# Kernel tuning notes

Hardware: AMD Instinct MI355X
Metric: run time of the kernel (lower is better)

The kernel has to match this reference:

```python
"""Two-layer hybrid streaming-encoder trunk.

Layer 0 (even): HGRN2 gated linear recurrence (mixer A) and Griffin RG-LRU (mixer B) run as
parallel head groups behind ONE combined input projection; each branch is Mamba-style widened
with its own SiLU gate path; the gated branch outputs are concatenated into ONE output projection.
Layer 1 (odd): Mamba-2 SSD mixer (grouped heads, causal depthwise conv on x/B/C, chunked scan,
SiLU gate + gated RMSNorm). Pre-RMSNorm before every layer, plain residual adds, final RMSNorm.
All mixers are causal per frame (hence chunk-causal with CHUNK = 64).

Input  x: (BATCH, SEQ, D_MODEL) float32
Output  : (BATCH, SEQ, D_MODEL) float32
"""
import jax, jax.numpy as jnp
from jax import lax
import numpy as np

D_MODEL = 4096
BATCH = 2
SEQ = 8192
DEPTH = 2

CHUNK = 64
EPS = 1e-6
CONV_W = 4
HG_DK = 128
HG_DV = 128
HG_HEADS = D_MODEL // HG_DK
HG_WIDTH = HG_HEADS * HG_DK
LRU_WIDTH = D_MODEL
LRU_BLOCK = 128
LRU_BLOCKS = LRU_WIDTH // LRU_BLOCK
LRU_C = 8.0
EVEN_IN = 4 * HG_WIDTH + 2 * LRU_WIDTH
EVEN_MIX = HG_WIDTH + LRU_WIDTH
SSD_INNER = 2 * D_MODEL
SSD_HEADDIM = 64
SSD_HEADS = SSD_INNER // SSD_HEADDIM
SSD_GROUPS = 8
SSD_HPG = SSD_HEADS // SSD_GROUPS
SSD_STATE = 128
SSD_CONV_DIM = SSD_INNER + 2 * SSD_GROUPS * SSD_STATE
ODD_IN = SSD_INNER + SSD_CONV_DIM + SSD_HEADS
N_EVEN = (DEPTH + 1) // 2
N_ODD = DEPTH // 2


def rmsnorm(x, w):
    xf = x.astype(jnp.float32)
    y = xf * lax.rsqrt(jnp.mean(xf * xf, axis=-1, keepdims=True) + EPS)
    return y * w.astype(jnp.float32)


def causal_conv(x, w, b):
    k_w = w.shape[0]
    s = x.shape[1]
    xp = jnp.pad(x, ((0, 0), (k_w - 1, 0), (0, 0)))
    out = b.astype(jnp.float32) + xp[:, 0:s] * w[0]
    for k in range(1, k_w):
        out = out + xp[:, k:k + s] * w[k]
    return out


def hgrn2(q_pre, f_pre, i_val, lb):
    bsz, s, _ = q_pre.shape
    n = s // CHUNK
    q = jax.nn.silu(q_pre.astype(jnp.float32))
    z = f_pre.astype(jnp.float32)
    lb = lb.astype(jnp.float32)
    logf = jnp.logaddexp(jnp.log(lb), jnp.log1p(-lb) + jax.nn.log_sigmoid(z))
    k = (1.0 - lb) * jax.nn.sigmoid(-z)

    def heads(t, d):
        return t.reshape(bsz, n, CHUNK, HG_HEADS, d).transpose(0, 3, 1, 2, 4)

    q, k, logf = heads(q, HG_DK), heads(k, HG_DK), heads(logf, HG_DK)
    v = heads(i_val.astype(jnp.float32), HG_DV)
    b = jnp.cumsum(logf, axis=3)
    ref = b[:, :, :, CHUNK // 2 - 1:CHUNK // 2]
    q_in = q * jnp.exp(b - ref)
    k_in = k * jnp.exp(ref - b)
    scores = jnp.einsum('bhnld,bhnsd->bhnls', q_in, k_in)
    causal = jnp.tril(jnp.ones((CHUNK, CHUNK), dtype=bool))
    scores = jnp.where(causal, scores, 0.0)
    o_intra = jnp.einsum('bhnls,bhnsv->bhnlv', scores, v)
    q_out = q * jnp.exp(b)
    k_st = k * jnp.exp(b[:, :, :, -1:] - b)
    g_last = jnp.exp(b[:, :, :, -1])

    def step(state, inp):
        qo, ks, vv, gl = inp
        o = jnp.einsum('bhld,bhdv->bhlv', qo, state)
        state = state * gl[..., None] + jnp.einsum('bhld,bhlv->bhdv', ks, vv)
        return state, o

    s0 = jnp.zeros((bsz, HG_HEADS, HG_DK, HG_DV), jnp.float32)
    xs = (jnp.moveaxis(q_out, 2, 0), jnp.moveaxis(k_st, 2, 0),
          jnp.moveaxis(v, 2, 0), jnp.moveaxis(g_last, 2, 0))
    _, o_inter = lax.scan(step, s0, xs)
    o = o_intra + jnp.moveaxis(o_inter, 0, 2)
    return o.transpose(0, 2, 3, 1, 4).reshape(bsz, s, HG_HEADS * HG_DV)


def _lin_combine(c1, c2):
    a1, b1 = c1
    a2, b2 = c2
    return a1 * a2, a2 * b1 + b2


def rglru(x, wa, ba, wx, bx, lam):
    bsz, s, _ = x.shape
    xf = x.astype(jnp.float32)
    xb = xf.reshape(bsz, s, LRU_BLOCKS, LRU_BLOCK)
    r = jax.nn.sigmoid(jnp.einsum('bsnj,njk->bsnk', xb, wa).reshape(bsz, s, LRU_WIDTH) + ba)
    ig = jax.nn.sigmoid(jnp.einsum('bsnj,njk->bsnk', xb, wx).reshape(bsz, s, LRU_WIDTH) + bx)
    log_a = -LRU_C * r * jax.nn.softplus(-lam.astype(jnp.float32))
    a = jnp.exp(log_a)
    u = jnp.sqrt(-jnp.expm1(2.0 * log_a)) * (ig * xf)
    _, h = lax.associative_scan(_lin_combine, (a, u), axis=1)
    return h


def ssd(x, dt, a_log, bm, cm, d_skip):
    bsz, s = x.shape[:2]
    n = s // CHUNK
    a = -jnp.exp(a_log.astype(jnp.float32))
    adt = (dt * a).reshape(bsz, n, CHUNK, SSD_GROUPS, SSD_HPG)
    cs = jnp.cumsum(adt, axis=2)
    xg = x.reshape(bsz, n, CHUNK, SSD_GROUPS, SSD_HPG, SSD_HEADDIM)
    xdt = xg * dt.reshape(bsz, n, CHUNK, SSD_GROUPS, SSD_HPG)[..., None]
    bc = bm.reshape(bsz, n, CHUNK, SSD_GROUPS, SSD_STATE)
    cc = cm.reshape(bsz, n, CHUNK, SSD_GROUPS, SSD_STATE)
    seg = cs[:, :, :, None] - cs[:, :, None, :]
    causal = jnp.tril(jnp.ones((CHUNK, CHUNK), dtype=bool))[:, :, None, None]
    decay = jnp.exp(jnp.where(causal, seg, -jnp.inf))
    cb = jnp.einsum('bnlgk,bnmgk->bnlmg', cc, bc)
    y_diag = jnp.einsum('bnlmgh,bnmghp->bnlghp', cb[..., None] * decay, xdt)
    dec_out = jnp.exp(cs)
    dec_st = jnp.exp(cs[:, :, -1:] - cs)
    g_last = jnp.exp(cs[:, :, -1])

    def step(state, inp):
        c_c, b_c, x_c, d_o, d_s, g_l = inp
        y = jnp.einsum('blgk,bghpk,blgh->blghp', c_c, state, d_o)
        state = state * g_l[..., None, None] + jnp.einsum('blgk,blgh,blghp->bghpk', b_c, d_s, x_c)
        return state, y

    s0 = jnp.zeros((bsz, SSD_GROUPS, SSD_HPG, SSD_HEADDIM, SSD_STATE), jnp.float32)
    xs = tuple(jnp.moveaxis(t, 1, 0) for t in (cc, bc, xdt, dec_out, dec_st, g_last))
    _, y_off = lax.scan(step, s0, xs)
    y = y_diag + jnp.moveaxis(y_off, 0, 1)
    y = y + xg * d_skip.reshape(SSD_GROUPS, SSD_HPG)[..., None]
    return y.reshape(bsz, s, SSD_INNER)


def even_layer(h, w_in, lb, a_norm_w, conv_w, conv_b, wa, ba, wx, bx, lam, w_out):
    proj = (h @ w_in).astype(jnp.float32)
    w = HG_WIDTH
    q = proj[..., 0:w]
    f = proj[..., w:2 * w]
    iv = proj[..., 2 * w:3 * w]
    g_a = proj[..., 3 * w:4 * w]
    x_b = proj[..., 4 * w:4 * w + LRU_WIDTH]
    g_b = proj[..., 4 * w + LRU_WIDTH:]
    o_a = rmsnorm(hgrn2(q, f, iv, lb), a_norm_w) * jax.nn.silu(g_a)
    o_b = rglru(causal_conv(x_b, conv_w, conv_b), wa, ba, wx, bx, lam) * jax.nn.silu(g_b)
    mix = jnp.concatenate([o_a, o_b], axis=-1).astype(h.dtype)
    return mix @ w_out


def odd_layer(h, w_in, conv_w, conv_b, dt_bias, a_log, d_skip, norm_w, w_out):
    bsz, s, _ = h.shape
    proj = (h @ w_in).astype(jnp.float32)
    z = proj[..., 0:SSD_INNER]
    xbc = proj[..., SSD_INNER:SSD_INNER + SSD_CONV_DIM]
    dt = proj[..., SSD_INNER + SSD_CONV_DIM:]
    xbc = jax.nn.silu(causal_conv(xbc, conv_w, conv_b))
    gk = SSD_GROUPS * SSD_STATE
    xs = xbc[..., 0:SSD_INNER].reshape(bsz, s, SSD_HEADS, SSD_HEADDIM)
    bm = xbc[..., SSD_INNER:SSD_INNER + gk].reshape(bsz, s, SSD_GROUPS, SSD_STATE)
    cm = xbc[..., SSD_INNER + gk:].reshape(bsz, s, SSD_GROUPS, SSD_STATE)
    dt = jax.nn.softplus(dt + dt_bias.astype(jnp.float32))
    y = ssd(xs, dt, a_log, bm, cm, d_skip.astype(jnp.float32))
    y = rmsnorm(y * jax.nn.silu(z), norm_w).astype(h.dtype)
    return y @ w_out


def setup_inputs(seed: int = 0) -> dict:
    key = jax.random.key(seed)
    ks = jax.random.split(key, 24)
    f32 = jnp.float32

    def nrm(k, shape, scale):
        return jax.random.normal(k, shape, f32) * scale

    x = jax.random.normal(ks[0], (BATCH, SEQ, D_MODEL), f32)
    norm_w = 1.0 + nrm(ks[1], (DEPTH, D_MODEL), 0.01)
    final_norm_w = 1.0 + nrm(ks[2], (D_MODEL,), 0.01)
    e_w_in = nrm(ks[3], (N_EVEN, D_MODEL, EVEN_IN), D_MODEL ** -0.5)
    lb_logits = nrm(ks[4], (DEPTH + 1, HG_WIDTH), 0.1)
    e_a_norm_w = 1.0 + nrm(ks[5], (N_EVEN, HG_WIDTH), 0.01)
    e_conv_w = nrm(ks[6], (N_EVEN, CONV_W, LRU_WIDTH), CONV_W ** -0.5)
    e_conv_b = nrm(ks[7], (N_EVEN, LRU_WIDTH), 0.01)
    e_wa = nrm(ks[8], (N_EVEN, LRU_BLOCKS, LRU_BLOCK, LRU_BLOCK), LRU_BLOCK ** -0.5)
    e_ba = nrm(ks[9], (N_EVEN, LRU_WIDTH), 0.01)
    e_wx = nrm(ks[10], (N_EVEN, LRU_BLOCKS, LRU_BLOCK, LRU_BLOCK), LRU_BLOCK ** -0.5)
    e_bx = nrm(ks[11], (N_EVEN, LRU_WIDTH), 0.01)
    a_pow = jax.random.uniform(ks[12], (N_EVEN, LRU_WIDTH), f32, 0.9, 0.999)
    a0 = a_pow ** (1.0 / LRU_C)
    e_lambda = jnp.log(a0) - jnp.log1p(-a0)
    e_w_out = nrm(ks[13], (N_EVEN, EVEN_MIX, D_MODEL), EVEN_MIX ** -0.5)
    o_w_in = nrm(ks[14], (N_ODD, D_MODEL, ODD_IN), D_MODEL ** -0.5)
    o_conv_w = nrm(ks[15], (N_ODD, CONV_W, SSD_CONV_DIM), CONV_W ** -0.5)
    o_conv_b = nrm(ks[16], (N_ODD, SSD_CONV_DIM), 0.01)
    dt0 = jnp.exp(jax.random.uniform(ks[17], (N_ODD, SSD_HEADS), f32, np.log(1e-3), np.log(1e-1)))
    o_dt_bias = dt0 + jnp.log(-jnp.expm1(-dt0))
    o_a_log = jnp.log(jax.random.uniform(ks[18], (N_ODD, SSD_HEADS), f32, 1.0, 16.0))
    o_d = 1.0 + nrm(ks[19], (N_ODD, SSD_HEADS), 0.1)
    o_norm_w = 1.0 + nrm(ks[20], (N_ODD, SSD_INNER), 0.01)
    o_w_out = nrm(ks[21], (N_ODD, SSD_INNER, D_MODEL), SSD_INNER ** -0.5)
    return {"x": x, "norm_w": norm_w, "e_w_in": e_w_in, "lb_logits": lb_logits,
            "e_a_norm_w": e_a_norm_w, "e_conv_w": e_conv_w, "e_conv_b": e_conv_b,
            "e_wa": e_wa, "e_ba": e_ba, "e_wx": e_wx, "e_bx": e_bx, "e_lambda": e_lambda,
            "e_w_out": e_w_out, "o_w_in": o_w_in, "o_conv_w": o_conv_w, "o_conv_b": o_conv_b,
            "o_dt_bias": o_dt_bias, "o_a_log": o_a_log, "o_d": o_d, "o_norm_w": o_norm_w,
            "o_w_out": o_w_out, "final_norm_w": final_norm_w}


def reference(x, norm_w, e_w_in, lb_logits, e_a_norm_w, e_conv_w, e_conv_b, e_wa, e_ba,
              e_wx, e_bx, e_lambda, e_w_out, o_w_in, o_conv_w, o_conv_b, o_dt_bias,
              o_a_log, o_d, o_norm_w, o_w_out, final_norm_w):
    lb_all = jnp.cumsum(jax.nn.softmax(lb_logits.astype(jnp.float32), axis=0), axis=0)
    h = x
    for l in range(DEPTH):
        hn = rmsnorm(h, norm_w[l]).astype(x.dtype)
        j = l // 2
        if l % 2 == 0:
            out = even_layer(hn, e_w_in[j], lb_all[l], e_a_norm_w[j], e_conv_w[j], e_conv_b[j],
                             e_wa[j], e_ba[j], e_wx[j], e_bx[j], e_lambda[j], e_w_out[j])
        else:
            out = odd_layer(hn, o_w_in[j], o_conv_w[j], o_conv_b[j], o_dt_bias[j], o_a_log[j],
                            o_d[j], o_norm_w[j], o_w_out[j])
        h = h + out.astype(x.dtype)
    return rmsnorm(h, final_norm_w).astype(x.dtype)
```

## Files before the change

kernel.hip:

```cpp
#include <hip/hip_runtime.h>
#include <cstdio>
#include <cstdint>

#ifndef MODE_MULTI
#define MODE_MULTI 0
#endif
#ifndef NAIVE_MIX0
#define NAIVE_MIX0 0
#endif
#ifndef NAIVE_MIX1
#define NAIVE_MIX1 0
#endif

#ifndef PROBE_REP
#define PROBE_REP 0
#endif

#ifndef PROBE_VAR
#define PROBE_VAR 0
#endif
#define GAS __attribute__((address_space(1)))
#define LAS __attribute__((address_space(3)))
#define DI __device__ __forceinline__
typedef unsigned short bf16;
// ... 488 lines not shown
    int tid, lane, wave;
    int vcu, G;
};

constexpr int TSTR = 144;
DI void p0_transpose_item(const float* W, int K, int N, bf16* WT, LAS uchar* scr, int item, int lane, const float* kscale = nullptr) {
    const int nblk = N / 64, kb = item / nblk, nb = item % nblk, k0 = 64 * kb, n0 = 64 * nb;
    const int q = lane >> 4, c16 = lane & 15;
    f32x4 v[16];
#pragma unroll
    for (int i = 0; i < 16; ++i) v[i] = *(const f32x4*)(W + (size_t)(k0 + 16 * q + i) * N + n0 + 4 * c16);
    if (kscale) {
#pragma unroll
        for (int i = 0; i < 16; ++i) v[i] = v[i] * kscale[k0 + 16 * q + i]; }
#pragma unroll
    for (int j = 0; j < 4; ++j) { u32x4 lo, hi;
        lo.x = pk2(v[0][j], v[1][j]); lo.y = pk2(v[2][j], v[3][j]); lo.z = pk2(v[4][j], v[5][j]); lo.w = pk2(v[6][j], v[7][j]);
        hi.x = pk2(v[8][j], v[9][j]); hi.y = pk2(v[10][j], v[11][j]); hi.z = pk2(v[12][j], v[13][j]); hi.w = pk2(v[14][j], v[15][j]);
        LAS uchar* p = scr + (4 * c16 + j) * TSTR + q * 32; *(LAS u32x4*)p = lo; *(LAS u32x4*)(p + 16) = hi; }
    asm volatile("s_waitcnt lgkmcnt(0)" ::: "memory");
    const int c = lane & 7, nr = lane >> 3;
#pragma unroll
    for (int r = 0; r < 8; ++r) { const int n = nr + 8 * r;
        *(u32x4*)(WT + (size_t)(n0 + n) * K + k0 + 8 * c) = *(const LAS u32x4*)(scr + n * TSTR + c * 16); }
    asm volatile("s_waitcnt lgkmcnt(0)" ::: "memory");
}
struct CvJob { const float* e_w_out; const float* o_w_in; const float* o_w_out; const float* kscale3; const float* kscale4; bf16 *W2, *W3, *W4; };
constexpr int CV_I2 = (K2 / 64) * (D / 64), CV_I3 = (D / 64) * (N3 / 64), CV_I4 = (K4 / 64) * (D / 64), CV_NIT = CV_I2 + CV_I3 + CV_I4;
DI void cv_decode(const CvJob& j, int idx, const float*& W, int& K, int& N, bf16*& WT, const float*& ks, int& item) {
    if (idx < CV_I2) { W = j.e_w_out; K = K2; N = D; WT = j.W2; ks = nullptr; item = idx; }
    else if (idx < CV_I2 + CV_I3) { W = j.o_w_in; K = D; N = N3; WT = j.W3; ks = j.kscale3; item = idx - CV_I2; }
    else { W = j.o_w_out; K = K4; N = D; WT = j.W4; ks = j.kscale4; item = idx - CV_I2 - CV_I3; }
}
DI void cv_issue(const CvJob& j, int idx, int lane, f32x4 (&v)[16]) {
    const float* W; int K, N, item; bf16* WT; const float* ks; cv_decode(j, idx, W, K, N, WT, ks, item);
    const int nblk = N / 64, kb = item / nblk, nb = item % nblk, k0 = 64 * kb, n0 = 64 * nb, q = lane >> 4, c16 = lane & 15;
#pragma unroll
    for (int i = 0; i < 16; ++i) v[i] = *(const f32x4*)(W + (size_t)(k0 + 16 * q + i) * N + n0 + 4 * c16);
}
DI void cv_finish(const CvJob& j, int idx, int lane, const f32x4 (&vin)[16], LAS uchar* scr) {
    const float* W; int K, N, item; bf16* WT; const float* ks; cv_decode(j, idx, W, K, N, WT, ks, item);
    const int nblk = N / 64, kb = item / nblk, nb = item % nblk, k0 = 64 * kb, n0 = 64 * nb, q = lane >> 4, c16 = lane & 15;
    f32x4 v[16], kv[4];
    if (ks) {
#pragma unroll
        for (int i = 0; i < 4; ++i) kv[i] = *(const f32x4*)(ks + k0 + 16 * q + 4 * i); }
    else {
#pragma unroll
        for (int i = 0; i < 4; ++i) kv[i] = (f32x4){1.f, 1.f, 1.f, 1.f}; }
#pragma unroll
    for (int i = 0; i < 16; ++i) v[i] = vin[i] * kv[i >> 2][i & 3];
#pragma unroll
    for (int jj = 0; jj < 4; ++jj) { u32x4 lo, hi;
        lo.x = pk2(v[0][jj], v[1][jj]); lo.y = pk2(v[2][jj], v[3][jj]); lo.z = pk2(v[4][jj], v[5][jj]); lo.w = pk2(v[6][jj], v[7][jj]);
        hi.x = pk2(v[8][jj], v[9][jj]); hi.y = pk2(v[10][jj], v[11][jj]); hi.z = pk2(v[12][jj], v[13][jj]); hi.w = pk2(v[14][jj], v[15][jj]);
        LAS uchar* p = scr + (4 * c16 + jj) * TSTR + q * 32; *(LAS u32x4*)p = lo; *(LAS u32x4*)(p + 16) = hi; }
    asm volatile("s_waitcnt lgkmcnt(0)" ::: "memory");
    const int c = lane & 7, nr = lane >> 3;
#pragma unroll
    for (int r = 0; r < 8; ++r) { const int n = nr + 8 * r;
        *(u32x4*)(WT + (size_t)(n0 + n) * K + k0 + 8 * c) = *(const LAS u32x4*)(scr + n * TSTR + c * 16); }
    asm volatile("s_waitcnt lgkmcnt(0)" ::: "memory");
}
DI void rms_row_to_bf16(const float* xrow, const float* w, bf16* orow, int lane) {
    const f32x4* xr = (const f32x4*)xrow + lane; const f32x4* wr = (const f32x4*)w + lane;
    f32x4 v[16]; float s = 0.f;
#pragma unroll
    for (int j = 0; j < 16; ++j) { v[j] = xr[64 * j]; s += (v[j].x * v[j].x + v[j].y * v[j].y) + (v[j].z * v[j].z + v[j].w * v[j].w); }
    const float rstd = __builtin_amdgcn_rsqf(wave_sum(s) * (1.f / 4096.f) + EPS);
    u32x2* o8 = (u32x2*)orow + lane;
#pragma unroll
    for (int j = 0; j < 16; ++j) { const f32x4 ww = wr[64 * j]; u32x2 p; p.x = pk2(v[j].x * rstd * ww.x, v[j].y * rstd * ww.y); p.y = pk2(v[j].z * rstd * ww.z, v[j].w * rstd * ww.w); o8[64 * j] = p; }
}
struct P0Args { const float* x; const float* norm_w; const float* e_w_in; const float* e_w_out; const float* o_w_in; const float* o_w_out; bf16 *W1, *W2, *W3, *W4, *HN; };
DI void p0_prologue(Frame& F, const P0Args& a) {
    LAS uchar* scr = F.lds + F.wave * 16384;
    const int gw = F.vcu * 8 + F.wave, NGW = F.G * 8;
    constexpr int I1 = (D / 64) * (N1 / 64);
    for (int it = gw; it < I1; it += NGW) p0_transpose_item(a.e_w_in, D, N1, a.W1, scr, it, F.lane);
    { u32x4* z = (u32x4*)(a.W3 + (size_t)N3 * D); const int nz = (N3P - N3) * D / 8; const u32x4 zero = {0u, 0u, 0u, 0u};
      for (int i = gw * 64 + F.lane; i < nz; i += NGW * 64) z[i] = zero; }
    for (int m = gw; m < M; m += NGW) rms_row_to_bf16(a.x + (size_t)m * D, a.norm_w, a.HN + (size_t)m * D, F.lane);
}
DI void p7_final(Frame& F, const bf16* in, float* out, const float* ssq, const float* fw) {
    const int gw = F.vcu * 8 + F.wave, NGW = F.G * 8;
    for (int m = gw; m < M; m += NGW) {
        const float rstd = __builtin_amdgcn_rsqf(ssq[m] * (1.f / 4096.f) + EPS);
        const u32x4* xr = (const u32x4*)(in + (size_t)m * D) + F.lane; f32x4* orow = (f32x4*)(out + (size_t)m * D) + 2 * F.lane; const f32x4* wr = (const f32x4*)fw + 2 * F.lane;
#pragma unroll
        for (int j = 0; j < 8; ++j) { const u32x4 w = xr[64 * j]; const f32x4 w0 = wr[128 * j], w1 = wr[128 * j + 1];
            orow[128 * j] = (f32x4){bflo(w.x), bfhi(w.x), bflo(w.y), bfhi(w.y)} * rstd * w0;
            orow[128 * j + 1] = (f32x4){bflo(w.z), bfhi(w.z), bflo(w.w), bfhi(w.w)} * rstd * w1; }
    }
}
template <int KSTEPS> DI f32x4 mma_tile(f32x4 acc, const LAS uchar* P, int sp, int p0, const LAS uchar* Q, int sq, int q0, int fr, int fq) {
// ... 52 lines not shown
    if (rg == 0) { *(f32x2*)(a.GLg + T * 128 + 2 * c2) = (f32x2){fexp2(bl[0]), fexp2(bl[1])}; *(f32x2*)(a.EREFg + T * 128 + 2 * c2) = (f32x2){eref[0], eref[1]}; }
    float ksv[2][8];
#pragma unroll
    for (int i = 0; i < 8; ++i) { float qi[2], ki[2];
#pragma unroll
        for (int j = 0; j < 2; ++j) { const float q = j ? bfhi(qc[i]) : bflo(qc[i]); const float qs = fsilu(q);
            const float e1 = fexp2(off[j] + cumv[i][j] - ref[j]), e2 = frcp(e1);
            qi[j] = qs * e1; ki[j] = kkv[i][j] * e2; ksv[j][i] = ki[j] * ebl[j]; }
        const int l = 8 * rg + i;
        *(LAS unsigned*)(QIN + l * S128 + c2 * 4) = pk2(qi[0], qi[1]);
        *(LAS unsigned*)(KIN + l * S128 + c2 * 4) = pk2(ki[0], ki[1]);
        }
#pragma unroll
    for (int j = 0; j < 2; ++j) { u32x4 p; p.x = pk2(ksv[j][0], ksv[j][1]); p.y = pk2(ksv[j][2], ksv[j][3]); p.z = pk2(ksv[j][4], ksv[j][5]); p.w = pk2(ksv[j][6], ksv[j][7]);
        *(LAS u32x4*)(KST + (2 * c2 + j) * S64 + rg * 16) = p; }
    LDS_BAR();
#pragma unroll
    for (int i = 0; i < 2; ++i) { const int c = tid + 512 * i, ln = c & 63;
        *(u32x4*)(a.Qg + T * 8192 + (size_t)c * 8) = *(const LAS u32x4*)(QIN + (16 * (c >> 8) + (ln & 15)) * S128 + ((c >> 6) & 3) * 64 + (ln >> 4) * 16);
        *(u32x4*)(a.KSTg + T * 8192 + (size_t)c * 8) = *(const LAS u32x4*)(KST + (16 * (c >> 7) + (ln & 15)) * S64 + ((c >> 6) & 1) * 64 + (ln >> 4) * 16); }
    { const int l0_ = 16 * (w & 3);
#pragma unroll
      for (int t = 0; t < 2; ++t) { const int s0 = 16 * ((w >> 2) * 2 + t);
          f32x4 sc = (f32x4){0.f, 0.f, 0.f, 0.f};
          if (s0 <= l0_ + 15) sc = mma_tile<4>(sc, KIN, S128, s0, QIN, S128, l0_, fr, fq);
          const int l = l0_ + fr, s = s0 + 4 * fq;
          u32x2 p; p.x = pk2(s <= l ? sc[0] : 0.f, s + 1 <= l ? sc[1] : 0.f); p.y = pk2(s + 2 <= l ? sc[2] : 0.f, s + 3 <= l ? sc[3] : 0.f);
          *(u32x2*)((char*)(a.Pg + T * 4096) + ((((w & 3) * 2 + (w >> 2)) * 64 + (2 * t + (fq >> 1)) * 16 + fr) * 16 + 8 * (fq & 1))) = p; } }
    }
#undef HP_LOAD
    LDS_BAR();
}

struct HgEa { unsigned v[4]; f32x4 er; };
struct HgOp { bf16x8 qf[4], pf[2], kf[2]; f32x4 g4; u32x2 ga; };
DI void hgrn2_scan_unit(Frame& F, const Mix0Args& a, int u) {
    const int tid = F.tid, w = F.wave, lane = F.lane, fr = lane & 15, fq = lane >> 4;
    const int b = u >> 7, h = (u >> 2) & 31, vs = u & 3;
    constexpr int VIMG = 32 * S64;
    LAS uchar* VT0 = F.lds; LAS uchar* STB0 = VT0 + 2 * VIMG;
    const int ltile = w & 3, jtile = w >> 2, l0_ = 16 * ltile, v0_ = 16 * jtile;
    const f32x4 anw = *(const f32x4*)(a.a_norm_w + h * 128 + vs * 32 + v0_ + 4 * fq);
    const int vv = tid & 31, lg = tid >> 5;
    for (int i = tid; i < 32 * S128 / 16; i += 512) ((LAS u32x4*)STB0)[i] = (u32x4){0u, 0u, 0u, 0u};
    f32x4 st[2] = {(f32x4){0.f, 0.f, 0.f, 0.f}, (f32x4){0.f, 0.f, 0.f, 0.f}};
    const size_t rowbase = (size_t)b * SEQ; const size_t Tb = ((size_t)(b * 32 + h)) * 128;
    const unsigned voq = (unsigned)((ltile * 256 + lane) * 16), vop = (unsigned)((ltile * 128 + lane) * 16), vok = (unsigned)((w * 128 + lane) * 16), vog = (unsigned)((16 * w + 4 * fq) * 4);
    unsigned vov[4];
#pragma unroll
    for (int i = 0; i < 4; ++i) vov[i] = (unsigned)((4 * lg + i) * N1 + C_I + h * 128 + vs * 32 + vv) * 2u;
    const unsigned voga = (unsigned)((l0_ + fr) * N1 + C_GA + h * 128 + vs * 32 + v0_ + 4 * fq) * 2u;
    const unsigned voo = (unsigned)((l0_ + fr) * a.out_ld + a.oa_col + h * 128 + vs * 32 + v0_ + 4 * fq) * 2u, vos = (unsigned)(l0_ + fr) * 4u;
    const char* const pQ = (const char*)a.Qg; const char* const pPm = (const char*)a.Pg; const char* const pK = (const char*)a.KSTg; const char* const pG = (const char*)a.GLg;
    const char* const pE = (const char*)a.EREFg; const char* const pP = (const char*)a.proj; char* const pO = (char*)a.outp; char* const pS = (char*)a.ssq_a;
    auto load_ea = [&](int n_, HgEa& r) __attribute__((always_inline)) {
        const char* uV = pP + (rowbase + (size_t)n_ * 64) * (size_t)(N1 * 2); const char* uE = pE + (Tb + n_) * 512;
#pragma unroll
        for (int i = 0; i < 4; ++i) r.v[i] = *(const unsigned short*)(uV + vov[i]);
        r.er = *(const f32x4*)(uE + vog); };
    auto load_g = [&](int n_, HgOp& r) __attribute__((always_inline)) { const char* uG = pG + (Tb + n_) * 512; const char* uGa = pP + (rowbase + (size_t)n_ * 64) * (size_t)(N1 * 2);
        r.g4 = *(const f32x4*)(uG + vog); r.ga = *(const u32x2*)(uGa + voga); };
    auto load_q = [&](int n_, HgOp& r) __attribute__((always_inline)) { const char* uQ = pQ + (Tb + n_) * 16384;
#pragma unroll
        for (int ks = 0; ks < 4; ++ks) r.qf[ks] = *(const bf16x8*)(uQ + ks * 1024 + voq); };
    auto load_pk = [&](int n_, HgOp& r) __attribute__((always_inline)) { const char* uPm = pPm + (Tb + n_) * 8192; const char* uK = pK + (Tb + n_) * 16384;
#pragma unroll
        for (int ks = 0; ks < 2; ++ks) { r.pf[ks] = *(const bf16x8*)(uPm + ks * 1024 + vop); r.kf[ks] = *(const bf16x8*)(uK + ks * 1024 + vok); } };
    auto load_op = [&](int n_, HgOp& r) __attribute__((always_inline)) { load_g(n_, r); load_q(n_, r); load_pk(n_, r); };
    u32x2 p_d = {0u, 0u}; float ss_d = 0.f;
    auto put = [&](int n_) __attribute__((always_inline)) {
        const size_t r0_ = rowbase + (size_t)n_ * 64;
        if (fq == 0) unsafeAtomicAdd((float*)(pS + r0_ * 4 + vos), ss_d);
        *(u32x2*)(pO + r0_ * (size_t)(a.out_ld * 2) + voo) = p_d; };
    auto stage = [&](const HgEa& e, LAS uchar* VT) __attribute__((always_inline)) {
        u32x2 p_; p_.x = e.v[0] | (e.v[1] << 16); p_.y = e.v[2] | (e.v[3] << 16); *(LAS u32x2*)(VT + vv * S64 + lg * 8) = p_; };
    bf16x8 v2[2][2]; f32x4 oacc;
    auto compute_o = [&](int n, const HgOp& o, LAS uchar* VTc) __attribute__((always_inline)) {
        LAS uchar* STBc = STB0 + (n & 1) * 32 * S128;
        bf16x8 sf[4];
#pragma unroll
        for (int ks = 0; ks < 4; ++ks) sf[ks] = *(const LAS bf16x8*)(STBc + (v0_ + fr) * S128 + ks * 64 + fq * 16);
#pragma unroll
        for (int ks = 0; ks < 2; ++ks) {
#pragma unroll
            for (int vt = 0; vt < 2; ++vt) v2[vt][ks] = *(const LAS bf16x8*)(VTc + (16 * vt + fr) * S64 + ks * 64 + fq * 16); }
        oacc = (f32x4){0.f, 0.f, 0.f, 0.f};
#pragma unroll
        for (int ks = 0; ks < 4; ++ks) oacc = __builtin_amdgcn_mfma_f32_16x16x32_bf16(sf[ks], o.qf[ks], oacc, 0, 0, 0); };
    auto compute_s = [&](int n, const HgOp& o, const f32x4 er_next) __attribute__((always_inline)) {
        LAS uchar* STBn = STB0 + ((n + 1) & 1) * 32 * S128;
#pragma unroll
        for (int ks = 0; ks < 2; ++ks) oacc = __builtin_amdgcn_mfma_f32_16x16x32_bf16(jtile ? v2[1][ks] : v2[0][ks], o.pf[ks], oacc, 0, 0, 0);
#pragma unroll
        for (int vt = 0; vt < 2; ++vt) { st[vt] = st[vt] * o.g4;
#pragma unroll
            for (int ks = 0; ks < 2; ++ks) st[vt] = __builtin_amdgcn_mfma_f32_16x16x32_bf16(o.kf[ks], v2[vt][ks], st[vt], 0, 0, 0);
            const f32x4 se = st[vt] * er_next;
            u32x2 p; p.x = pk2(se[0], se[1]); p.y = pk2(se[2], se[3]);
            *(LAS u32x2*)(STBn + (16 * vt + fr) * S128 + (16 * w + 4 * fq) * 2) = p; }
        const float ss = (oacc[0] * oacc[0] + oacc[1] * oacc[1]) + (oacc[2] * oacc[2] + oacc[3] * oacc[3]);
        ss_d = fq_sum(ss);
        const float g0 = bflo(o.ga.x), g1 = bfhi(o.ga.x), g2 = bflo(o.ga.y), g3 = bfhi(o.ga.y);
        p_d.x = pk2(oacc[0] * anw[0] * fsilu(g0), oacc[1] * anw[1] * fsilu(g1)); p_d.y = pk2(oacc[2] * anw[2] * fsilu(g2), oacc[3] * anw[3] * fsilu(g3)); };
    auto step = [&](int n, HgEa& ea, HgEa& eb, HgOp& oa, HgOp& ob) __attribute__((always_inline)) {
        asm volatile("" : "+v"(ea.v[0]), "+v"(ea.v[1]), "+v"(ea.v[2]), "+v"(ea.v[3]), "+v"(ea.er), "+v"(oa.g4), "+v"(oa.ga) :: "memory");
        asm volatile("" : "+v"(oa.qf[0]), "+v"(oa.qf[1]), "+v"(oa.qf[2]), "+v"(oa.qf[3]), "+v"(oa.pf[0]), "+v"(oa.pf[1]), "+v"(oa.kf[0]), "+v"(oa.kf[1]) :: "memory");
        if (n > 0) put(n - 1);
        if (n + 2 < NCH) load_ea(n + 2, eb);
        if (n + 1 < NCH) load_g(n + 1, ob);
        if (n + 1 < NCH) stage(ea, VT0 + ((n + 1) & 1) * VIMG);
        __builtin_amdgcn_sched_barrier(0);
        if (n + 1 < NCH) load_q(n + 1, ob);
        __builtin_amdgcn_sched_barrier(0);
        compute_o(n, oa, VT0 + (n & 1) * VIMG);
        __builtin_amdgcn_sched_barrier(0);
        if (n + 1 < NCH) load_pk(n + 1, ob);
        __builtin_amdgcn_sched_barrier(0);
        compute_s(n, oa, ea.er);
        LDS_BAR(); };
    HgEa e0, e1; HgOp o0, o1;
    load_ea(0, e0); load_op(0, o0);
    stage(e0, VT0);
    load_ea(1, e1);
    LDS_BAR();
    for (int n = 0; n < NCH; n += 2) { step(n, e1, e0, o0, o1); step(n + 1, e0, e1, o1, o0); }
    put(NCH - 1);
}


DI void rglru_scan_unit(Frame& F, const Mix0Args& a, int u) {
    const int tid = F.tid, w = F.wave, lane = F.lane, fr = lane & 15, fq = lane >> 4;
    const int b = u >> 7, nb = (u >> 2) & 31, qq = u & 3, cb = nb * 128;
    LAS uchar* XC0 = F.lds; LAS uchar* WAT = XC0 + 2 * 64 * S128; LAS uchar* WXT = WAT + 32 * S128;
    LAS float* SEG0 = (LAS float*)(WXT + 32 * S128); LAS float* HPREV = SEG0 + 2 * 1024;
    LAS uchar* CVS = F.lds + 65536 + w * 9216;
    const int gw = F.vcu * 8 + w, NGW = F.G * 8; const bool cv_on = (u == F.vcu);
    f32x4 cvv[16];
#pragma unroll
    for (int i = 0; i < 16; ++i) cvv[i] = (f32x4){0.f, 0.f, 0.f, 0.f};
    { const int j = tid & 31, kg = tid >> 5; float wv[8], xv[8];
#pragma unroll
      for (int i = 0; i < 8; ++i) { const size_t o = ((size_t)(nb * 128 + 8 * kg + i)) * 128 + qq * 32 + j; wv[i] = a.wa[o]; xv[i] = a.wx[o]; }
      u32x4 p; p.x = pk2(wv[0], wv[1]); p.y = pk2(wv[2], wv[3]); p.z = pk2(wv[4], wv[5]); p.w = pk2(wv[6], wv[7]); *(LAS u32x4*)(WAT + j * S128 + kg * 16) = p;
      p.x = pk2(xv[0], xv[1]); p.y = pk2(xv[2], xv[3]); p.z = pk2(xv[4], xv[5]); p.w = pk2(xv[6], xv[7]); *(LAS u32x4*)(WXT + j * S128 + kg * 16) = p; }
    if (tid < 64) HPREV[tid] = 0.f;
    const int c2 = tid & 63, rg = tid >> 6;
    float cw[4][2], cbs[2];
#pragma unroll
    for (int j = 0; j < 2; ++j) { const int ch = cb + 2 * c2 + j; cbs[j] = a.conv_b[ch];
#pragma unroll
        for (int k = 0; k < 4; ++k) cw[k][j] = a.conv_w[k * 4096 + ch]; }
    const int ltile = w & 3, jtile = w >> 2, l0_ = 16 * ltile, jj = 16 * jtile + fr, co = cb + qq * 32 + jj;
    const float bav = a.ba[co], bxv = a.bx[co], sp8l2 = 8.0f * LOG2E * log1pf(__expf(-a.lam[co]));
    const size_t rowbase = (size_t)b * SEQ;
    const bf16* xcol = a.proj + C_XB + cb + 2 * c2;
    const bf16* gbcol = a.proj + C_GB + co; bf16* obcol = a.outp + a.ob_col + co;
    unsigned xr[11], gbr[4];
#define RG_LOAD(n_) do { const long r0_ = (long)rowbase + (long)(n_) * 64; \
        _Pragma("unroll") for (int i = 0; i < 11; ++i) xr[i] = ((n_) == 0 && 8 * rg - 3 + i < 0) ? 0u : *(const unsigned*)(xcol + (size_t)(r0_ + 8 * rg - 3 + i) * N1); \
        _Pragma("unroll") for (int i = 0; i < 4; ++i) gbr[i] = *(const unsigned short*)(gbcol + (size_t)(r0_ + l0_ + 4 * fq + i) * N1); } while (0)
#define RG_STAGE(xc_) do { LAS uchar* X_ = (xc_); \
        _Pragma("unroll") for (int i = 0; i < 8; ++i) { f32x2 s2 = (f32x2){cbs[0], cbs[1]}; \
            _Pragma("unroll") for (int k = 0; k < 4; ++k) s2 += (f32x2){cw[k][0], cw[k][1]} * (f32x2){bflo(xr[i + k]), bfhi(xr[i + k])}; \
            *(LAS unsigned*)(X_ + (8 * rg + i) * S128 + c2 * 4) = pk2(s2.x, s2.y); } } while (0)
    RG_LOAD(0);
    RG_STAGE(XC0);
    unsigned gb_cur[4];
#pragma unroll
    for (int i = 0; i < 4; ++i) gb_cur[i] = gbr[i];
    RG_LOAD(1);
    LDS_BAR();
    for (int n = 0; n < NCH; ++n) {
        const size_t row0 = rowbase + (size_t)n * 64;
        LAS uchar* XCc = XC0 + (n & 1) * 64 * S128; LAS uchar* XCn = XC0 + ((n + 1) & 1) * 64 * S128;
        LAS float* SEGA = SEG0 + (n & 1) * 1024; LAS float* SEGH = SEGA + 512;
        unsigned gb_next[4];
#pragma unroll
        for (int i = 0; i < 4; ++i) gb_next[i] = gbr[i];
        if (n + 1 < NCH) RG_STAGE(XCn);
        if (n + 2 < NCH) RG_LOAD(n + 2);
        if (cv_on && (n & 3) == 0) { const int idx = (n >> 2) * NGW + gw; if (idx < CV_NIT) cv_issue(a.cv, idx, lane, cvv); }
        const f32x4 zero4 = (f32x4){0.f, 0.f, 0.f, 0.f};
        float av[4], uv[4]; float Aseg = 1.f, Hseg = 0.f;
        { bf16x8 xf[4], waf[4], wxf[4]; unsigned xcr[4];
#pragma unroll
          for (int ks = 0; ks < 4; ++ks) { xf[ks] = *(const LAS bf16x8*)(XCc + (l0_ + fr) * S128 + ks * 64 + fq * 16);
              waf[ks] = *(const LAS bf16x8*)(WAT + (16 * jtile + fr) * S128 + ks * 64 + fq * 16); wxf[ks] = *(const LAS bf16x8*)(WXT + (16 * jtile + fr) * S128 + ks * 64 + fq * 16); }
#pragma unroll
          for (int r = 0; r < 4; ++r) xcr[r] = *(const LAS unsigned short*)(XCc + (l0_ + 4 * fq + r) * S128 + (qq * 32 + jj) * 2);
          f32x4 R = zero4, I = zero4;
#pragma unroll
          for (int ks = 0; ks < 4; ++ks) { R = __builtin_amdgcn_mfma_f32_16x16x32_bf16(xf[ks], waf[ks], R, 0, 0, 0); I = __builtin_amdgcn_mfma_f32_16x16x32_bf16(xf[ks], wxf[ks], I, 0, 0, 0); }
#pragma unroll
          for (int r = 0; r < 4; ++r) {
              const float rr = fsigmoid(R[r] + bav), ig = fsigmoid(I[r] + bxv);
              const float aa = fexp2(-sp8l2 * rr); const float om = __builtin_fmaf(-aa, aa, 1.0f);
              av[r] = aa; uv[r] = __builtin_sqrtf(om) * (ig * bf2f(xcr[r]));
              Hseg = aa * Hseg + uv[r]; Aseg *= aa; } }
        const int sgi = ltile * 4 + fq;
        SEGA[sgi * 32 + jj] = Aseg; SEGH[sgi * 32 + jj] = Hseg;
        LDS_BAR();
        float carry = HPREV[(n & 1) * 32 + jj]; float sa[15], sh[15];
#pragma unroll
        for (int s = 0; s < 15; ++s) { sa[s] = SEGA[s * 32 + jj]; sh[s] = SEGH[s * 32 + jj]; }
#pragma unroll
        for (int s = 0; s < 15; ++s) carry = (s < sgi) ? sa[s] * carry + sh[s] : carry;
#pragma unroll
        for (int r = 0; r < 4; ++r) { carry = av[r] * carry + uv[r];
            const float o = carry * fsilu(bf2f(gb_cur[r]));
            obcol[(row0 + l0_ + 4 * fq + r) * a.out_ld] = (bf16)(pk2(o, 0.f) & 0xffffu); }
        if (sgi == 15) HPREV[((n + 1) & 1) * 32 + jj] = carry;
#pragma unroll
        for (int i = 0; i < 4; ++i) gb_cur[i] = gb_next[i];
        if (cv_on && (n & 3) == 2) { const int idx = (n >> 2) * NGW + gw; if (idx < CV_NIT) cv_finish(a.cv, idx, lane, cvv, CVS); }
    }
    if (cv_on) for (int sl = NCH / 4; sl * NGW + gw < CV_NIT; ++sl) { cv_issue(a.cv, sl * NGW + gw, lane, cvv); cv_finish(a.cv, sl * NGW + gw, lane, cvv, CVS); }
#undef RG_LOAD
#undef RG_STAGE
    LDS_BAR();
}
struct Mix1Args { bf16* proj; const float* conv_w; const float* conv_b; const float* dt_bias; const float* a_log; const float* d_skip; const float* norm_w; float* ssq_y; bf16* outp; int out_ld, o_col;
                  bf16* Cg; bf16* BTg; bf16* CBg; float* TABg; int var; const float* dtp; };
constexpr int SX = 144;

DI void ssd_prep_unit(Frame& F, const Mix1Args& a, int U) {
    const int tid = F.tid, w = F.wave, lane = F.lane, fr = lane & 15, fq = lane >> 4;
    const int g = U & 7, n = (U >> 3) & 127, b = U >> 10;
    LAS uchar* CC = F.lds; LAS uchar* BC = CC + 64 * S128; LAS uchar* BT = BC + 64 * S128;
    const int c2 = tid & 63, rg = tid >> 6;
    float bw[4][2], bb[2], cw[4][2], cbs[2];
#pragma unroll
    for (int j = 0; j < 2; ++j) { const int chb = 8192 + g * 128 + 2 * c2 + j, chc = 9216 + g * 128 + 2 * c2 + j;
        bb[j] = a.conv_b[chb]; cbs[j] = a.conv_b[chc];
#pragma unroll
        for (int k = 0; k < 4; ++k) { bw[k][j] = a.conv_w[k * 10240 + chb]; cw[k][j] = a.conv_w[k * 10240 + chc]; } }
    const long r0 = (long)b * SEQ + (long)n * 64 + 8 * rg - 3;
    const bf16* bcol = a.proj + C_B + g * 128 + 2 * c2;
    const bf16* ccol = a.proj + C_C + g * 128 + 2 * c2;
    unsigned bc[11], cc[11];
#pragma unroll
    for (int i = 0; i < 11; ++i) { const bool zz = (n == 0 && 8 * rg - 3 + i < 0);
        bc[i] = zz ? 0u : *(const unsigned*)(bcol + (size_t)(r0 + i) * N3P); cc[i] = zz ? 0u : *(const unsigned*)(ccol + (size_t)(r0 + i) * N3P); }
    { float bt[2][8];
#pragma unroll
      for (int i = 0; i < 8; ++i) { float vb[2], vc[2];
#pragma unroll
          for (int j = 0; j < 2; ++j) { float sb = bb[j], sc = cbs[j];
#pragma unroll
              for (int k = 0; k < 4; ++k) { sb += bw[k][j] * (j ? bfhi(bc[i + k]) : bflo(bc[i + k])); sc += cw[k][j] * (j ? bfhi(cc[i + k]) : bflo(cc[i + k])); }
              vb[j] = fsilu(sb); vc[j] = fsilu(sc); bt[j][i] = vb[j]; }
// ... 378 lines not shown
```

Measured before the change: 7.891 ms.

## Spread weight-conversion loads across scan steps and widen HGRN2 V loads

The RG-LRU scan now splits the background fp32-to-bf16 weight-conversion load into four quarter loads, one per scan step, with the finish deferred to the next group. This spreads global-load pressure and register use instead of issuing 16 vector loads at once. The gate-branch load is also split out and issued one step ahead. HGRN2 V loads change from four 16-bit loads to two 32-bit loads, and the segment-scan LDS layout is transposed so each lane reads its prefixes with vector LDS reads. The new control flow, including a wrap-around index for out-of-range conversion items, adds complexity and the risk of redundant or mis-scheduled work.

```diff
diff --git a/kernel.hip b/kernel.hip
--- a/kernel.hip
+++ b/kernel.hip
@@ -544,13 +544,15 @@
     else if (idx < CV_I2 + CV_I3) { W = j.o_w_in; K = D; N = N3; WT = j.W3; ks = j.kscale3; item = idx - CV_I2; }
     else { W = j.o_w_out; K = K4; N = D; WT = j.W4; ks = j.kscale4; item = idx - CV_I2 - CV_I3; }
 }
-DI void cv_issue(const CvJob& j, int idx, int lane, f32x4 (&v)[16]) {
+DI void cv_issue_q(const CvJob& j, int idx, int lane, f32x4 (&v)[4], int r0) {
     const float* W; int K, N, item; bf16* WT; const float* ks; cv_decode(j, idx, W, K, N, WT, ks, item);
     const int nblk = N / 64, kb = item / nblk, nb = item % nblk, k0 = 64 * kb, n0 = 64 * nb, q = lane >> 4, c16 = lane & 15;
-#pragma unroll
-    for (int i = 0; i < 16; ++i) v[i] = *(const f32x4*)(W + (size_t)(k0 + 16 * q + i) * N + n0 + 4 * c16);
-}
-DI void cv_finish(const CvJob& j, int idx, int lane, const f32x4 (&vin)[16], LAS uchar* scr) {
+    const char* ub = (const char*)(W + (size_t)(k0 + r0) * N + n0);
+    const unsigned vo = (unsigned)((16 * q) * N + 4 * c16) * 4u;
+#pragma unroll
+    for (int i = 0; i < 4; ++i) v[i] = *(const f32x4*)(ub + (size_t)i * N * 4 + vo);
+}
+DI void cv_finish(const CvJob& j, int idx, int lane, const f32x4 (&q0)[4], const f32x4 (&q1)[4], const f32x4 (&q2)[4], const f32x4 (&q3)[4], LAS uchar* scr) {
     const float* W; int K, N, item; bf16* WT; const float* ks; cv_decode(j, idx, W, K, N, WT, ks, item);
     const int nblk = N / 64, kb = item / nblk, nb = item % nblk, k0 = 64 * kb, n0 = 64 * nb, q = lane >> 4, c16 = lane & 15;
     f32x4 v[16], kv[4];
@@ -561,7 +563,7 @@
 #pragma unroll
         for (int i = 0; i < 4; ++i) kv[i] = (f32x4){1.f, 1.f, 1.f, 1.f}; }
 #pragma unroll
-    for (int i = 0; i < 16; ++i) v[i] = vin[i] * kv[i >> 2][i & 3];
+    for (int i = 0; i < 16; ++i) v[i] = (i < 4 ? q0[i & 3] : i < 8 ? q1[i & 3] : i < 12 ? q2[i & 3] : q3[i & 3]) * kv[i >> 2][i & 3];
 #pragma unroll
     for (int jj = 0; jj < 4; ++jj) { u32x4 lo, hi;
         lo.x = pk2(v[0][jj], v[1][jj]); lo.y = pk2(v[2][jj], v[3][jj]); lo.z = pk2(v[4][jj], v[5][jj]); lo.w = pk2(v[6][jj], v[7][jj]);
@@ -570,9 +572,11 @@
     asm volatile("s_waitcnt lgkmcnt(0)" ::: "memory");
     const int c = lane & 7, nr = lane >> 3;
 #pragma unroll
-    for (int r = 0; r < 8; ++r) { const int n = nr + 8 * r;
-        *(u32x4*)(WT + (size_t)(n0 + n) * K + k0 + 8 * c) = *(const LAS u32x4*)(scr + n * TSTR + c * 16); }
-    asm volatile("s_waitcnt lgkmcnt(0)" ::: "memory");
+    for (int hf = 0; hf < 2; ++hf) {
+#pragma unroll
+        for (int r = 4 * hf; r < 4 * hf + 4; ++r) { const int n = nr + 8 * r;
+            *(u32x4*)(WT + (size_t)(n0 + n) * K + k0 + 8 * c) = *(const LAS u32x4*)(scr + n * TSTR + c * 16); }
+        asm volatile("s_waitcnt lgkmcnt(0)" ::: "memory"); }
 }
 DI void rms_row_to_bf16(const float* xrow, const float* w, bf16* orow, int lane) {
     const f32x4* xr = (const f32x4*)xrow + lane; const f32x4* wr = (const f32x4*)w + lane;
@@ -691,7 +695,7 @@
     LDS_BAR();
 }
 
-struct HgEa { unsigned v[4]; f32x4 er; };
+struct HgEa { unsigned v[2]; f32x4 er; };
 struct HgOp { bf16x8 qf[4], pf[2], kf[2]; f32x4 g4; u32x2 ga; };
 DI void hgrn2_scan_unit(Frame& F, const Mix0Args& a, int u) {
     const int tid = F.tid, w = F.wave, lane = F.lane, fr = lane & 15, fq = lane >> 4;
@@ -700,14 +704,14 @@
     LAS uchar* VT0 = F.lds; LAS uchar* STB0 = VT0 + 2 * VIMG;
     const int ltile = w & 3, jtile = w >> 2, l0_ = 16 * ltile, v0_ = 16 * jtile;
     const f32x4 anw = *(const f32x4*)(a.a_norm_w + h * 128 + vs * 32 + v0_ + 4 * fq);
-    const int vv = tid & 31, lg = tid >> 5;
+    const int vp = tid & 15, lr = tid >> 4;
     for (int i = tid; i < 32 * S128 / 16; i += 512) ((LAS u32x4*)STB0)[i] = (u32x4){0u, 0u, 0u, 0u};
     f32x4 st[2] = {(f32x4){0.f, 0.f, 0.f, 0.f}, (f32x4){0.f, 0.f, 0.f, 0.f}};
     const size_t rowbase = (size_t)b * SEQ; const size_t Tb = ((size_t)(b * 32 + h)) * 128;
     const unsigned voq = (unsigned)((ltile * 256 + lane) * 16), vop = (unsigned)((ltile * 128 + lane) * 16), vok = (unsigned)((w * 128 + lane) * 16), vog = (unsigned)((16 * w + 4 * fq) * 4);
-    unsigned vov[4];
-#pragma unroll
-    for (int i = 0; i < 4; ++i) vov[i] = (unsigned)((4 * lg + i) * N1 + C_I + h * 128 + vs * 32 + vv) * 2u;
+    unsigned vov[2];
+#pragma unroll
+    for (int i = 0; i < 2; ++i) vov[i] = (unsigned)((2 * lr + i) * N1 + C_I + h * 128 + vs * 32 + 2 * vp) * 2u;
     const unsigned voga = (unsigned)((l0_ + fr) * N1 + C_GA + h * 128 + vs * 32 + v0_ + 4 * fq) * 2u;
     const unsigned voo = (unsigned)((l0_ + fr) * a.out_ld + a.oa_col + h * 128 + vs * 32 + v0_ + 4 * fq) * 2u, vos = (unsigned)(l0_ + fr) * 4u;
     const char* const pQ = (const char*)a.Qg; const char* const pPm = (const char*)a.Pg; const char* const pK = (const char*)a.KSTg; const char* const pG = (const char*)a.GLg;
@@ -715,7 +719,7 @@
     auto load_ea = [&](int n_, HgEa& r) __attribute__((always_inline)) {
         const char* uV = pP + (rowbase + (size_t)n_ * 64) * (size_t)(N1 * 2); const char* uE = pE + (Tb + n_) * 512;
 #pragma unroll
-        for (int i = 0; i < 4; ++i) r.v[i] = *(const unsigned short*)(uV + vov[i]);
+        for (int i = 0; i < 2; ++i) r.v[i] = *(const unsigned*)(uV + vov[i]);
         r.er = *(const f32x4*)(uE + vog); };
     auto load_g = [&](int n_, HgOp& r) __attribute__((always_inline)) { const char* uG = pG + (Tb + n_) * 512; const char* uGa = pP + (rowbase + (size_t)n_ * 64) * (size_t)(N1 * 2);
         r.g4 = *(const f32x4*)(uG + vog); r.ga = *(const u32x2*)(uGa + voga); };
@@ -732,7 +736,7 @@
         if (fq == 0) unsafeAtomicAdd((float*)(pS + r0_ * 4 + vos), ss_d);
         *(u32x2*)(pO + r0_ * (size_t)(a.out_ld * 2) + voo) = p_d; };
     auto stage = [&](const HgEa& e, LAS uchar* VT) __attribute__((always_inline)) {
-        u32x2 p_; p_.x = e.v[0] | (e.v[1] << 16); p_.y = e.v[2] | (e.v[3] << 16); *(LAS u32x2*)(VT + vv * S64 + lg * 8) = p_; };
+        *(LAS unsigned*)(VT + (2 * vp) * S64 + lr * 4) = (e.v[0] & 0xffffu) | (e.v[1] << 16); *(LAS unsigned*)(VT + (2 * vp + 1) * S64 + lr * 4) = (e.v[0] >> 16) | (e.v[1] & 0xffff0000u); };
     bf16x8 v2[2][2]; f32x4 oacc;
     auto compute_o = [&](int n, const HgOp& o, LAS uchar* VTc) __attribute__((always_inline)) {
         LAS uchar* STBc = STB0 + (n & 1) * 32 * S128;
@@ -762,7 +766,7 @@
         const float g0 = bflo(o.ga.x), g1 = bfhi(o.ga.x), g2 = bflo(o.ga.y), g3 = bfhi(o.ga.y);
         p_d.x = pk2(oacc[0] * anw[0] * fsilu(g0), oacc[1] * anw[1] * fsilu(g1)); p_d.y = pk2(oacc[2] * anw[2] * fsilu(g2), oacc[3] * anw[3] * fsilu(g3)); };
     auto step = [&](int n, HgEa& ea, HgEa& eb, HgOp& oa, HgOp& ob) __attribute__((always_inline)) {
-        asm volatile("" : "+v"(ea.v[0]), "+v"(ea.v[1]), "+v"(ea.v[2]), "+v"(ea.v[3]), "+v"(ea.er), "+v"(oa.g4), "+v"(oa.ga) :: "memory");
+        asm volatile("" : "+v"(ea.v[0]), "+v"(ea.v[1]), "+v"(ea.er), "+v"(oa.g4), "+v"(oa.ga) :: "memory");
         asm volatile("" : "+v"(oa.qf[0]), "+v"(oa.qf[1]), "+v"(oa.qf[2]), "+v"(oa.qf[3]), "+v"(oa.pf[0]), "+v"(oa.pf[1]), "+v"(oa.kf[0]), "+v"(oa.kf[1]) :: "memory");
         if (n > 0) put(n - 1);
         if (n + 2 < NCH) load_ea(n + 2, eb);
@@ -787,22 +791,23 @@
 }
 
 
+template <int Q> struct CvQ { static constexpr int value = Q; };
 DI void rglru_scan_unit(Frame& F, const Mix0Args& a, int u) {
     const int tid = F.tid, w = F.wave, lane = F.lane, fr = lane & 15, fq = lane >> 4;
     const int b = u >> 7, nb = (u >> 2) & 31, qq = u & 3, cb = nb * 128;
     LAS uchar* XC0 = F.lds; LAS uchar* WAT = XC0 + 2 * 64 * S128; LAS uchar* WXT = WAT + 32 * S128;
-    LAS float* SEG0 = (LAS float*)(WXT + 32 * S128); LAS float* HPREV = SEG0 + 2 * 1024;
+    LAS float* SEG0 = (LAS float*)(WXT + 32 * S128); LAS float* HPREV = SEG0 + 16;
     LAS uchar* CVS = F.lds + 65536 + w * 9216;
     const int gw = F.vcu * 8 + w, NGW = F.G * 8; const bool cv_on = (u == F.vcu);
-    f32x4 cvv[16];
-#pragma unroll
-    for (int i = 0; i < 16; ++i) cvv[i] = (f32x4){0.f, 0.f, 0.f, 0.f};
+    f32x4 cq0[4], cq1[4], cq2[4], cq3[4];
+#pragma unroll
+    for (int i = 0; i < 4; ++i) cq0[i] = cq1[i] = cq2[i] = cq3[i] = (f32x4){0.f, 0.f, 0.f, 0.f};
     { const int j = tid & 31, kg = tid >> 5; float wv[8], xv[8];
 #pragma unroll
       for (int i = 0; i < 8; ++i) { const size_t o = ((size_t)(nb * 128 + 8 * kg + i)) * 128 + qq * 32 + j; wv[i] = a.wa[o]; xv[i] = a.wx[o]; }
       u32x4 p; p.x = pk2(wv[0], wv[1]); p.y = pk2(wv[2], wv[3]); p.z = pk2(wv[4], wv[5]); p.w = pk2(wv[6], wv[7]); *(LAS u32x4*)(WAT + j * S128 + kg * 16) = p;
       p.x = pk2(xv[0], xv[1]); p.y = pk2(xv[2], xv[3]); p.z = pk2(xv[4], xv[5]); p.w = pk2(xv[6], xv[7]); *(LAS u32x4*)(WXT + j * S128 + kg * 16) = p; }
-    if (tid < 64) HPREV[tid] = 0.f;
+    if (tid < 64) HPREV[(tid & 31) * 20 + (tid >> 5)] = 0.f;
     const int c2 = tid & 63, rg = tid >> 6;
     float cw[4][2], cbs[2];
 #pragma unroll
@@ -816,7 +821,8 @@
     const bf16* gbcol = a.proj + C_GB + co; bf16* obcol = a.outp + a.ob_col + co;
     unsigned xr[11], gbr[4];
 #define RG_LOAD(n_) do { const long r0_ = (long)rowbase + (long)(n_) * 64; \
-        _Pragma("unroll") for (int i = 0; i < 11; ++i) xr[i] = ((n_) == 0 && 8 * rg - 3 + i < 0) ? 0u : *(const unsigned*)(xcol + (size_t)(r0_ + 8 * rg - 3 + i) * N1); \
+        _Pragma("unroll") for (int i = 0; i < 11; ++i) xr[i] = ((n_) == 0 && 8 * rg - 3 + i < 0) ? 0u : *(const unsigned*)(xcol + (size_t)(r0_ + 8 * rg - 3 + i) * N1); } while (0)
+#define RG_LOADG(n_) do { const long r0_ = (long)rowbase + (long)(n_) * 64; \
         _Pragma("unroll") for (int i = 0; i < 4; ++i) gbr[i] = *(const unsigned short*)(gbcol + (size_t)(r0_ + l0_ + 4 * fq + i) * N1); } while (0)
 #define RG_STAGE(xc_) do { LAS uchar* X_ = (xc_); \
         _Pragma("unroll") for (int i = 0; i < 8; ++i) { f32x2 s2 = (f32x2){cbs[0], cbs[1]}; \
@@ -825,20 +831,22 @@
     RG_LOAD(0);
     RG_STAGE(XC0);
     unsigned gb_cur[4];
-#pragma unroll
-    for (int i = 0; i < 4; ++i) gb_cur[i] = gbr[i];
-    RG_LOAD(1);
+    RG_LOAD(1); RG_LOADG(0);
     LDS_BAR();
-    for (int n = 0; n < NCH; ++n) {
+    const int nsl = cv_on ? min(NCH / 4, max(0, (CV_NIT - 8 * F.vcu + NGW - 1) / NGW)) : 0;
+    auto rg_step = [&](int n, auto cvt) __attribute__((always_inline)) {
+        constexpr int CQ = decltype(cvt)::value; constexpr bool CV = CQ >= 0;
         const size_t row0 = rowbase + (size_t)n * 64;
         LAS uchar* XCc = XC0 + (n & 1) * 64 * S128; LAS uchar* XCn = XC0 + ((n + 1) & 1) * 64 * S128;
-        LAS float* SEGA = SEG0 + (n & 1) * 1024; LAS float* SEGH = SEGA + 512;
-        unsigned gb_next[4];
-#pragma unroll
-        for (int i = 0; i < 4; ++i) gb_next[i] = gbr[i];
+        LAS float* SEGA = SEG0 + (n & 1) * 1280; LAS float* SEGH = SEGA + 640;
+#pragma unroll
+        for (int i = 0; i < 4; ++i) gb_cur[i] = gbr[i];
         if (n + 1 < NCH) RG_STAGE(XCn);
+        if constexpr (CQ == 0) { if (n > 0) { const int ip = ((n >> 2) - 1) * NGW + gw; if (ip < CV_NIT) cv_finish(a.cv, ip, lane, cq0, cq1, cq2, cq3, CVS); } }
         if (n + 2 < NCH) RG_LOAD(n + 2);
-        if (cv_on && (n & 3) == 0) { const int idx = (n >> 2) * NGW + gw; if (idx < CV_NIT) cv_issue(a.cv, idx, lane, cvv); }
+        if (n + 1 < NCH) RG_LOADG(n + 1);
+        if constexpr (CV) { int idx = (n >> 2) * NGW + gw; idx = idx < CV_NIT ? idx : idx - CV_NIT;
+            if constexpr (CQ == 0) cv_issue_q(a.cv, idx, lane, cq0, 0); else if constexpr (CQ == 1) cv_issue_q(a.cv, idx, lane, cq1, 4); else if constexpr (CQ == 2) cv_issue_q(a.cv, idx, lane, cq2, 8); else cv_issue_q(a.cv, idx, lane, cq3, 12); }
         const f32x4 zero4 = (f32x4){0.f, 0.f, 0.f, 0.f};
         float av[4], uv[4]; float Aseg = 1.f, Hseg = 0.f;
         { bf16x8 xf[4], waf[4], wxf[4]; unsigned xcr[4];
@@ -857,24 +865,29 @@
               av[r] = aa; uv[r] = __builtin_sqrtf(om) * (ig * bf2f(xcr[r]));
               Hseg = aa * Hseg + uv[r]; Aseg *= aa; } }
         const int sgi = ltile * 4 + fq;
-        SEGA[sgi * 32 + jj] = Aseg; SEGH[sgi * 32 + jj] = Hseg;
+        SEGA[jj * 20 + sgi] = Aseg; SEGH[jj * 20 + sgi] = Hseg;
         LDS_BAR();
-        float carry = HPREV[(n & 1) * 32 + jj]; float sa[15], sh[15];
-#pragma unroll
-        for (int s = 0; s < 15; ++s) { sa[s] = SEGA[s * 32 + jj]; sh[s] = SEGH[s * 32 + jj]; }
+        float carry = HPREV[jj * 20 + (n & 1)]; float sa[15], sh[15];
+        { f32x4 a4[4], h4[4];
+#pragma unroll
+          for (int i = 0; i < 4; ++i) { a4[i] = *(const LAS f32x4*)(SEGA + jj * 20 + 4 * i); h4[i] = *(const LAS f32x4*)(SEGH + jj * 20 + 4 * i); }
+#pragma unroll
+          for (int s = 0; s < 15; ++s) { sa[s] = a4[s >> 2][s & 3]; sh[s] = h4[s >> 2][s & 3]; } }
 #pragma unroll
         for (int s = 0; s < 15; ++s) carry = (s < sgi) ? sa[s] * carry + sh[s] : carry;
 #pragma unroll
         for (int r = 0; r < 4; ++r) { carry = av[r] * carry + uv[r];
             const float o = carry * fsilu(bf2f(gb_cur[r]));
             obcol[(row0 + l0_ + 4 * fq + r) * a.out_ld] = (bf16)(pk2(o, 0.f) & 0xffffu); }
-        if (sgi == 15) HPREV[((n + 1) & 1) * 32 + jj] = carry;
-#pragma unroll
-        for (int i = 0; i < 4; ++i) gb_cur[i] = gb_next[i];
-        if (cv_on && (n & 3) == 2) { const int idx = (n >> 2) * NGW + gw; if (idx < CV_NIT) cv_finish(a.cv, idx, lane, cvv, CVS); }
-    }
-    if (cv_on) for (int sl = NCH / 4; sl * NGW + gw < CV_NIT; ++sl) { cv_issue(a.cv, sl * NGW + gw, lane, cvv); cv_finish(a.cv, sl * NGW + gw, lane, cvv, CVS); }
+        if (sgi == 15) HPREV[jj * 20 + ((n + 1) & 1)] = carry;
+    };
+    int n = 0;
+    for (; n < 4 * nsl; n += 4) { rg_step(n, CvQ<0>{}); rg_step(n + 1, CvQ<1>{}); rg_step(n + 2, CvQ<2>{}); rg_step(n + 3, CvQ<3>{}); }
+    if (nsl > 0 && (nsl - 1) * NGW + gw < CV_NIT) cv_finish(a.cv, (nsl - 1) * NGW + gw, lane, cq0, cq1, cq2, cq3, CVS);
+    for (; n < NCH; ++n) rg_step(n, CvQ<-1>{});
+    if (cv_on) for (int sl = NCH / 4; sl * NGW + gw < CV_NIT; ++sl) { const int ix = sl * NGW + gw; cv_issue_q(a.cv, ix, lane, cq0, 0); cv_issue_q(a.cv, ix, lane, cq1, 4); cv_issue_q(a.cv, ix, lane, cq2, 8); cv_issue_q(a.cv, ix, lane, cq3, 12); cv_finish(a.cv, ix, lane, cq0, cq1, cq2, cq3, CVS); }
 #undef RG_LOAD
+#undef RG_LOADG
 #undef RG_STAGE
     LDS_BAR();
 }
```

Result: no change. 7.838 ms, median of 2 (-0.7%).
